# Optimization experiments

Measured on AMD Instinct MI355X. Metric: run time of the kernel, lower is better.

The kernel has to match this reference:

```python
import math
import jax
import jax.numpy as jnp
from jax import lax

D_MODEL = 1024
BATCH = 16
SEQ = 256
DEPTH = 2
DEC_BATCH = 2
DEC_SEQ = 2048
PAST_LEN = 256

F32 = jnp.float32
GRID_W = 64
BRANCH = D_MODEL // 4
MIX_WIDTH = 4 * BRANCH
EPS = 1e-6
ROPE_BASE = 10000.0
Q_BLOCK = 128
DA_HEADS = 4
DA_V = BRANCH // DA_HEADS
DA_QK = DA_V // 2
S5_CH = 16
S5_GROUPS = BRANCH // S5_CH
S5_STATE = 64
S5_DT_MIN = 1e-3
S5_DT_MAX = 1e-1
HG_HEADS = 4
HG_DK = BRANCH // HG_HEADS
HG_DV = BRANCH // HG_HEADS
HG_CHUNK = 64
MLA_HEADS = 4
MLA_NOPE = 64
MLA_ROPE = 32
MLA_V = BRANCH // MLA_HEADS
MLA_Q_RANK = 192
MLA_KV_RANK = 128

IN_SIZES = (
    DA_HEADS * 2 * DA_QK,
    DA_HEADS * 2 * DA_QK,
    DA_HEADS * DA_V,
    BRANCH,
    BRANCH,
    BRANCH,
    HG_HEADS * HG_DK,
    HG_HEADS * HG_DK,
    HG_HEADS * HG_DK,
    HG_HEADS * HG_DV,
    BRANCH,
    MLA_Q_RANK,
    MLA_KV_RANK,
    MLA_ROPE,
    BRANCH,
)
IN_WIDTH = sum(IN_SIZES)


def rms_norm(x):
    xf = x.astype(F32)
    return xf * lax.rsqrt(jnp.mean(xf * xf, axis=-1, keepdims=True) + EPS)


def split_columns(z):
    out, start = [], 0
    for n in IN_SIZES:
        out.append(z[..., start:start + n])
        start += n
    return out


def rope_2d(x, row, col):
    half = x.shape[-1] // 2
    nf = half // 2
    inv_freq = ROPE_BASE ** (-jnp.arange(nf, dtype=F32) / nf)
    bshape = (1, x.shape[1]) + (1,) * (x.ndim - 3) + (nf,)
    xf = x.astype(F32)

    def rot(xp, pos):
        ang = (pos.astype(F32)[:, None] * inv_freq).reshape(bshape)
        cos, sin = jnp.cos(ang), jnp.sin(ang)
        x1, x2 = xp[..., :nf], xp[..., nf:]
        return jnp.concatenate([x1 * cos - x2 * sin, x1 * sin + x2 * cos], axis=-1)

    return jnp.concatenate([rot(xf[..., :half], row), rot(xf[..., half:], col)], axis=-1).astype(x.dtype)


def over_query_blocks(fn, q):
    B, L = q.shape[:2]
    nb = L // Q_BLOCK
    qb = jnp.moveaxis(q.reshape((B, nb, Q_BLOCK) + q.shape[2:]), 1, 0)
    o = jnp.moveaxis(lax.map(fn, qb), 0, 1)
    return o.reshape((B, L) + o.shape[3:])


def blocked_attention(q, k, v, scale):
    def one(qb):
        s = jnp.einsum("bqhd,bkhd->bhqk", qb, k).astype(F32) * scale
        p = jax.nn.softmax(s, axis=-1).astype(v.dtype)
        return jnp.einsum("bhqk,bkhd->bqhd", p, v)
    return over_query_blocks(one, q)


def diff_attn_branch(q_in, k_in, v_in, gate, lam_vec, norm_g, lam_init, pos, ctx):
    B, L, _ = q_in.shape
    dt = q_in.dtype
    q = q_in.reshape(B, L, DA_HEADS, 2, DA_QK)
    k = k_in.reshape(B, L, DA_HEADS, 2, DA_QK)
    v = v_in.reshape(B, L, DA_HEADS, DA_V)
    if ctx is None:
        q_r, k_all, v_all = q, k, v
    else:
        ck, cv = ctx
        q_r = rope_2d(q, *pos)
        ck = ck.astype(dt).reshape(ck.shape[:3] + (2, DA_QK))
        k_all = jnp.concatenate([rope_2d(k, *pos), ck], axis=1)
        v_all = jnp.concatenate([v, cv.astype(dt)], axis=1)
    lv = lam_vec.astype(F32)
    lam = jnp.exp(jnp.sum(lv[0] * lv[1])) - jnp.exp(jnp.sum(lv[2] * lv[3])) + lam_init
    sm_scale = DA_QK ** -0.5

    def block(qb):
        s = jnp.einsum("bqhcd,bkhcd->bchqk", qb, k_all).astype(F32) * sm_scale
        p = jax.nn.softmax(s, axis=-1)
        a = (p[:, 0] - lam * p[:, 1]).astype(v_all.dtype)
        return jnp.einsum("bhqk,bkhd->bqhd", a, v_all)

    o = over_query_blocks(block, q_r)
    o = rms_norm(o) * norm_g.astype(F32) * (1.0 - lam_init)
    out = o.reshape(B, L, BRANCH) * jax.nn.silu(gate.astype(F32))
    return out.astype(dt), (k.reshape(B, L, DA_HEADS, 2 * DA_QK), v)


def s5_discretize(a_re, a_im, log_dt, b_re, b_im):
    a_re, a_im = a_re.astype(F32), a_im.astype(F32)
    step = jnp.exp(log_dt.astype(F32))[:, None]
    mag = jnp.exp(a_re * step)
    ab_re, ab_im = mag * jnp.cos(a_im * step), mag * jnp.sin(a_im * step)
    den = a_re * a_re + a_im * a_im
    f_re = ((ab_re - 1.0) * a_re + ab_im * a_im) / den
    f_im = (ab_im * a_re - (ab_re - 1.0) * a_im) / den
    b_re, b_im = b_re.astype(F32), b_im.astype(F32)
    bb_re = f_re[..., None] * b_re - f_im[..., None] * b_im
    bb_im = f_re[..., None] * b_im + f_im[..., None] * b_re
    return ab_re, ab_im, bb_re, bb_im


def s5_scan(u, ab_re, ab_im, bb_re, bb_im, h0, reverse):
    bu_re = jnp.einsum("gph,blgh->blgp", bb_re, u)
    bu_im = jnp.einsum("gph,blgh->blgp", bb_im, u)
    a_re = jnp.broadcast_to(ab_re, bu_re.shape)
    a_im = jnp.broadcast_to(ab_im, bu_re.shape)

    def combine(e1, e2):
        a1r, a1i, b1r, b1i = e1
        a2r, a2i, b2r, b2i = e2
        return (a2r * a1r - a2i * a1i, a2r * a1i + a2i * a1r,
                a2r * b1r - a2i * b1i + b2r, a2r * b1i + a2i * b1r + b2i)

    ar, ai, hr, hi = lax.associative_scan(combine, (a_re, a_im, bu_re, bu_im), axis=1, reverse=reverse)
    if h0 is not None:
        h0r, h0i = h0[0][:, None], h0[1][:, None]
        hr, hi = hr + ar * h0r - ai * h0i, hi + ar * h0i + ai * h0r
    return hr, hi


def s5_branch(u, gate, P, l, h0):
    B, L, _ = u.shape
    uf = u.astype(F32)
    ug = uf.reshape(B, L, S5_GROUPS, S5_CH)
    y = uf * P["s5_d"][l].astype(F32)
    finals = []
    for d in range(2):
        ab_re, ab_im, bb_re, bb_im = s5_discretize(P["s5_a_re"][l, d], P["s5_a_im"][l, d], P["s5_log_dt"][l, d],
                                                   P["s5_b_re"][l, d], P["s5_b_im"][l, d])
        init = None if h0 is None else (h0[:, d, ..., 0].astype(F32), h0[:, d, ..., 1].astype(F32))
        hr, hi = s5_scan(ug, ab_re, ab_im, bb_re, bb_im, init, reverse=(d == 1))
        c_re, c_im = P["s5_c_re"][l, d].astype(F32), P["s5_c_im"][l, d].astype(F32)
        y = y + (jnp.einsum("ghp,blgp->blgh", c_re, hr)
                 - jnp.einsum("ghp,blgp->blgh", c_im, hi)).reshape(B, L, BRANCH)
        if h0 is None:
            t = L - 1 if d == 0 else 0
            finals.append(jnp.stack([hr[:, t], hi[:, t]], axis=-1))
    glu = jax.nn.gelu(y) @ P["s5_w_glu"][l].astype(F32)
    out = glu[..., :BRANCH] * jax.nn.sigmoid(glu[..., BRANCH:]) * jax.nn.silu(gate.astype(F32))
    state = jnp.stack(finals, axis=1) if h0 is None else None
    return out.astype(u.dtype), state


def hgrn_chunkwise(q, k, v, g, s0):
    B, L, H, _ = q.shape
    n = L // HG_CHUNK

    def chunks(t):
        return jnp.moveaxis(t.reshape(B, n, HG_CHUNK, H, t.shape[-1]), 1, 0)

    causal = jnp.tril(jnp.ones((HG_CHUNK, HG_CHUNK), dtype=bool))[None, :, :, None, None]

    def step(S, inp):
        qc, kc, vc, gc = inp
        b = jnp.cumsum(gc, axis=1)
        decay = jnp.exp(jnp.where(causal, b[:, :, None] - b[:, None, :], -jnp.inf))
        scores = jnp.einsum("bthd,btshd,bshd->bhts", qc, decay, kc)
        o = (jnp.einsum("bhts,bshv->bthv", scores, vc)
             + jnp.einsum("bthd,bhdv->bthv", qc * jnp.exp(b), S))
        b_last = b[:, -1]
        S = S * jnp.exp(b_last)[..., None] + jnp.einsum("bshd,bshv->bhdv", kc * jnp.exp(b_last[:, None] - b), vc)
        return S, o

    S, o = lax.scan(step, s0, (chunks(q), chunks(k), chunks(v), chunks(g)))
    return jnp.moveaxis(o, 0, 1).reshape(B, L, H, v.shape[-1]), S


def hgrn_branch(q, ff, fb, iv, gate, lb_l, norm_g, s0):
    B, L, _ = q.shape
    shp = (B, L, HG_HEADS, HG_DK)
    qf = q.astype(F32).reshape(shp)
    vf = iv.astype(F32).reshape(B, L, HG_HEADS, HG_DV)
    o, finals = None, []
    for d, zf in enumerate((ff, fb)):
        lb = lb_l[d].reshape(HG_HEADS, HG_DK)
        z = zf.astype(F32).reshape(shp)
        log_f = jnp.log(lb + (1.0 - lb) * jax.nn.sigmoid(z))
        k = (1.0 - lb) * jax.nn.sigmoid(-z)
        init = jnp.zeros((B, HG_HEADS, HG_DK, HG_DV), F32) if s0 is None else s0[:, d].astype(F32)
        if d == 0:
            od, Sd = hgrn_chunkwise(qf, k, vf, log_f, init)
        else:
            od, Sd = hgrn_chunkwise(jnp.flip(qf, 1), jnp.flip(k, 1), jnp.flip(vf, 1), jnp.flip(log_f, 1), init)
            od = jnp.flip(od, 1)
        o = od if o is None else o + od
        finals.append(Sd)
    o = rms_norm(o) * norm_g.astype(F32)
    out = o.reshape(B, L, BRANCH) * jax.nn.silu(gate.astype(F32))
    state = jnp.stack(finals, axis=1) if s0 is None else None
    return out.astype(q.dtype), state


def mla_branch(cq, ckv, kr, gate, P, l, pos, ctx):
    B, L, _ = cq.shape
    dt = cq.dtype
    q = (rms_norm(cq) * P["mla_q_norm"][l].astype(F32)).astype(dt) @ P["mla_w_uq"][l]
    q = q.reshape(B, L, MLA_HEADS, MLA_NOPE + MLA_ROPE)
    ckv_n = (rms_norm(ckv) * P["mla_kv_norm"][l].astype(F32)).astype(dt)
    if ctx is None:
        ckv_all, kr_all = ckv_n, kr
    else:
        q = jnp.concatenate([q[..., :MLA_NOPE], rope_2d(q[..., MLA_NOPE:], *pos)], axis=-1)
        kr_lat = rope_2d(kr[:, :, None, :], *pos)[:, :, 0]
        ckv_all = jnp.concatenate([ckv_n, ctx[0].astype(dt)], axis=1)
        kr_all = jnp.concatenate([kr_lat, ctx[1].astype(dt)], axis=1)
    Lk = ckv_all.shape[1]
    kv = (ckv_all @ P["mla_w_ukv"][l]).reshape(B, Lk, MLA_HEADS, MLA_NOPE + MLA_V)
    k = jnp.concatenate([kv[..., :MLA_NOPE],
                         jnp.broadcast_to(kr_all[:, :, None, :], (B, Lk, MLA_HEADS, MLA_ROPE))], axis=-1)
    o = blocked_attention(q, k, kv[..., MLA_NOPE:], (MLA_NOPE + MLA_ROPE) ** -0.5)
    out = o.reshape(B, L, BRANCH).astype(F32) * jax.nn.silu(gate.astype(F32))
    return out.astype(dt), (ckv_n, kr)


def trunk_layer(x, mod, P, l, pos, ctx):
    dt = x.dtype
    shift, scale, gate = jnp.split(mod.astype(F32), 3, axis=-1)
    h = (rms_norm(x) * (1.0 + scale) + shift).astype(dt)
    (da_q, da_k, da_v, da_g, s5_u, s5_g, hg_q, hg_ff, hg_fb, hg_i, hg_g,
# ... rest of the reference not shown
```

## Files before the change

kernel.hip:

```cpp
#include <hip/hip_runtime.h>
#include <hip/hip_cooperative_groups.h>
#include <stdint.h>
#include <stdio.h>
namespace cg = cooperative_groups;

typedef unsigned short bf16_t;
using bf16x8 = __attribute__((ext_vector_type(8))) short;
using f32x4 = __attribute__((ext_vector_type(4))) float;
using f32x16 = __attribute__((ext_vector_type(16))) float;
#define DEV __device__ __forceinline__

constexpr int NTOK = 8192, NCTX = 4096, ZW = 3456, INW = 3424, KROWS = 8704;
constexpr int Z_DAQ = 0, Z_DAK = 256, Z_DAV = 512, Z_DAG = 768, Z_S5U = 1024, Z_S5G = 1280, Z_HGQ = 1536, Z_HGFF = 1792,
              Z_HGFB = 2048, Z_HGI = 2304, Z_HGG = 2560, Z_CQ = 2816, Z_CKV = 3008, Z_KR = 3136, Z_MLAG = 3168;
constexpr size_t O_YP = 0, O_DK = 8388608, O_DV = 10485760, O_S5 = 12582912, O_HG = 12713984, O_CKV = 13762560, O_KR = 14811136;
constexpr float EPS = 1e-6f;

constexpr size_t al256(size_t x) { return (x + 255) & ~(size_t)255; }
constexpr size_t WS_WIN = 0;
constexpr size_t WS_WOUT = WS_WIN + (size_t)2 * ZW * 1024 * 2;
constexpr size_t WS_WGLU = WS_WOUT + (size_t)2 * 1024 * 1024 * 2;
constexpr size_t WS_WUQ = WS_WGLU + (size_t)2 * 512 * 256 * 2;
constexpr size_t WS_WUKV = WS_WUQ + (size_t)2 * 384 * 192 * 2;
constexpr size_t WS_MODP = WS_WUKV + (size_t)2 * 512 * 128 * 2;
// ... 805 lines not shown
    float off = 0.f;
#pragma unroll
    for (int q = 0; q < 3; ++q) off += (q < rq) ? bq[d * HS + q * 16 + 15] : 0.f;
    __syncthreads();
    {
        float4* dst = (float4*)(bq + d * HS + rq * 16);
        dst[0] = make_float4(v[0] + off, v[1] + off, v[2] + off, v[3] + off);
        dst[1] = make_float4(v[4] + off, v[5] + off, v[6] + off, v[7] + off);
        dst[2] = make_float4(v[8] + off, v[9] + off, v[10] + off, v[11] + off);
        dst[3] = make_float4(v[12] + off, v[13] + off, v[14] + off, v[15] + off);
    }
    __syncthreads();
}
DEV void hga_block(const P& p, int l, int item, char* smem) {
    float* kk = (float*)smem;
    float* bq = kk + 64 * HS;
    float* vv = bq + 64 * HS;
    const int dir = item & 1, hd = (item >> 1) & 3, gc = item >> 3;
    const float* z = (const float*)(p.ws + WS_Z);
    const int tid = ltid();
    __syncthreads();
    {
        const int vq = (tid & 15) * 4, i0 = tid >> 4;
#pragma unroll
        for (int k = 0; k < 4; ++k) {
            int i = i0 + 16 * k;
            int tok = gc * 64 + (dir ? 63 - i : i);
            *(float4*)(vv + i * 64 + vq) = *(const float4*)(z + (size_t)tok * ZW + Z_HGI + hd * 64 + vq);
        }
    }
    hg_load(p, l, gc, hd, dir, nullptr, kk, bq, false);
    {
        const int d = tid & 63, rq = tid >> 6;
        const float bl = bq[d * HS + 63];
        float4* kp = (float4*)(kk + d * HS + rq * 16);
        const float4* bp = (const float4*)(bq + d * HS + rq * 16);
#pragma unroll
        for (int k = 0; k < 4; ++k) {
            float4 kv = kp[k], bv = bp[k];
            kv.x *= __expf(bl - bv.x); kv.y *= __expf(bl - bv.y); kv.z *= __expf(bl - bv.z); kv.w *= __expf(bl - bv.w);
            kp[k] = kv;
        }
    }
    __syncthreads();
    float* S = (float*)(p.ws + WS_HGS) + (size_t)item * 4096;
    float* Dd = (float*)(p.ws + WS_HGD) + (size_t)item * 64;
    if (tid < 64) Dd[tid] = __expf(bq[tid * HS + 63]);
    const int db = (tid >> 4) * 4, vb = (tid & 15) * 4;
    float acc[4][4];
#pragma unroll
    for (int a = 0; a < 4; ++a)
#pragma unroll
        for (int b = 0; b < 4; ++b) acc[a][b] = 0.f;
#pragma unroll 2
    for (int i = 0; i < 64; i += 4) {
        float4 kd[4], v4[4];
#pragma unroll
        for (int a = 0; a < 4; ++a) kd[a] = *(const float4*)(kk + (db + a) * HS + i);
#pragma unroll
        for (int ii = 0; ii < 4; ++ii) v4[ii] = *(const float4*)(vv + (i + ii) * 64 + vb);
#pragma unroll
        for (int a = 0; a < 4; ++a) {
            const float ka[4] = {kd[a].x, kd[a].y, kd[a].z, kd[a].w};
#pragma unroll
            for (int ii = 0; ii < 4; ++ii) {
                acc[a][0] += ka[ii] * v4[ii].x; acc[a][1] += ka[ii] * v4[ii].y; acc[a][2] += ka[ii] * v4[ii].z; acc[a][3] += ka[ii] * v4[ii].w;
            }
        }
    }
#pragma unroll
    for (int a = 0; a < 4; ++a) *(float4*)(S + (db + a) * 64 + vb) = make_float4(acc[a][0], acc[a][1], acc[a][2], acc[a][3]);
    __syncthreads();
}
DEV void hgc_block(const P& p, int l, int item) {
    const int chain = item >> 4, sl = item & 15;
    const int dir = chain & 1, hd = (chain >> 1) & 3, seq = chain >> 3;
    const int e = sl * 256 + ltid();
    const int nch = seq < 16 ? 4 : 32, gcb = seq < 16 ? seq * 4 : 64 + (seq - 16) * 32;
    const float* Sb = (const float*)(p.ws + WS_HGS);
    float* Sn = p.out + O_YP;
    const float* Db = (const float*)(p.ws + WS_HGD);
    float S = 0.f;
    if (seq >= 16) S = p.st_hg[(size_t)((((seq - 16) * 2 + l) * 2 + dir) * 4 + hd) * 4096 + e];
    for (int c0 = 0; c0 < nch; c0 += 4) {
        float dS[4], Dv[4];
        size_t its[4];
#pragma unroll
        for (int k = 0; k < 4; ++k) {
            int c = dir ? nch - 1 - (c0 + k) : c0 + k;
            its[k] = (size_t)((gcb + c) * 4 + hd) * 2 + dir;
            dS[k] = Sb[its[k] * 4096 + e];
            Dv[k] = Db[its[k] * 64 + (e >> 6)];
        }
#pragma unroll
        for (int k = 0; k < 4; ++k) {
            Sn[its[k] * 4096 + e] = S;
            S = S * Dv[k] + dS[k];
        }
    }
    if (seq < 16) p.out[O_HG + (size_t)(((seq * 2 + l) * 2 + dir) * 4 + hd) * 4096 + e] = S;
}
DEV void hgb_block(const P& p, int l, int item, char* smem) {
    float* qq = (float*)smem;
    float* kk = qq + 64 * HS;
    float* bq = kk + 64 * HS;
    float* sc = bq + 64 * HS;
    const int hd = item & 3, gc = item >> 2;
    const float* z = (const float*)(p.ws + WS_Z);
    const int tid = ltid();
    __syncthreads();
    const int tb = (tid >> 4) * 4, vb = (tid & 15) * 4;
    float o[4][4];
#pragma unroll
    for (int a = 0; a < 4; ++a)
#pragma unroll
        for (int b = 0; b < 4; ++b) o[a][b] = 0.f;
#pragma nounroll
    for (int dir = 0; dir < 2; ++dir) {
        hg_load(p, l, gc, hd, dir, qq, kk, bq, true);
        const float* Sin = (const float*)(p.out + O_YP) + (size_t)((gc * 4 + hd) * 2 + dir) * 4096;
        const int pvq = (tid & 15) * 4, pr0 = tid >> 4;
#define HG_PF(k_, pvk_, psk_)                                                                     \
        {                                                                                             \
            const int i_ = pr0 + 16 * (k_);                                                           \
            const int tok_ = gc * 64 + (dir ? 63 - i_ : i_);                                          \
            pvk_ = *(const float4*)(z + (size_t)tok_ * ZW + Z_HGI + hd * 64 + pvq);                   \
            psk_ = *(const float4*)(Sin + i_ * 64 + pvq);                                             \
        }
        float4 pv0, pv1, pv2, pv3, ps0, ps1, ps2, ps3;
        HG_PF(0, pv0, ps0) HG_PF(1, pv1, ps1) HG_PF(2, pv2, ps2) HG_PF(3, pv3, ps3)
        {
            const int ib = (tid >> 4) * 4, sbk = (tid & 15) * 4;
            float a[4][4];
#pragma unroll
            for (int x = 0; x < 4; ++x)
#pragma unroll
                for (int y = 0; y < 4; ++y) a[x][y] = 0.f;
            if (sbk < ib) {
#pragma unroll 2
                for (int d = 0; d < 64; ++d) {
                    const float4 qi = *(const float4*)(qq + d * HS + ib), bi = *(const float4*)(bq + d * HS + ib);
                    const float4 ks = *(const float4*)(kk + d * HS + sbk), bs = *(const float4*)(bq + d * HS + sbk);
                    const float br = bi.x;
                    const float qe[4] = {qi.x, qi.y * __expf(bi.y - br), qi.z * __expf(bi.z - br), qi.w * __expf(bi.w - br)};
                    const float kf[4] = {ks.x * __expf(br - bs.x), ks.y * __expf(br - bs.y), ks.z * __expf(br - bs.z), ks.w * __expf(br - bs.w)};
#pragma unroll
                    for (int x = 0; x < 4; ++x)
#pragma unroll
                        for (int y = 0; y < 4; ++y) a[x][y] += qe[x] * kf[y];
                }
            } else if (sbk == ib) {
#pragma unroll 2
                for (int d = 0; d < 64; ++d) {
                    const float4 qi = *(const float4*)(qq + d * HS + ib), bi = *(const float4*)(bq + d * HS + ib);
                    const float4 ks = *(const float4*)(kk + d * HS + sbk);
                    const float qx[4] = {qi.x, qi.y, qi.z, qi.w}, bx[4] = {bi.x, bi.y, bi.z, bi.w}, ky[4] = {ks.x, ks.y, ks.z, ks.w};
#pragma unroll
                    for (int x = 0; x < 4; ++x)
#pragma unroll
                        for (int y = 0; y < 4; ++y)
                            if (y <= x) a[x][y] += qx[x] * ky[y] * __expf(bx[x] - bx[y]);
                }
            }
#pragma unroll
            for (int y = 0; y < 4; ++y) *(float4*)(sc + (sbk + y) * HS + ib) = make_float4(a[0][y], a[1][y], a[2][y], a[3][y]);
        }
        __syncthreads();
        float* vt_ = kk;
        float* st_ = bq;
        *(float4*)(vt_ + (pr0 + 0) * 64 + pvq) = pv0; *(float4*)(vt_ + (pr0 + 16) * 64 + pvq) = pv1;
        *(float4*)(vt_ + (pr0 + 32) * 64 + pvq) = pv2; *(float4*)(vt_ + (pr0 + 48) * 64 + pvq) = pv3;
        {
            const int d = tid & 63, rq = tid >> 6;
            float4* qp = (float4*)(qq + d * HS + rq * 16);
            const float4* bp = (const float4*)(bq + d * HS + rq * 16);
#pragma unroll
            for (int k = 0; k < 4; ++k) {
                float4 qv = qp[k], bv = bp[k];
                qv.x *= __expf(bv.x); qv.y *= __expf(bv.y); qv.z *= __expf(bv.z); qv.w *= __expf(bv.w);
                qp[k] = qv;
            }
        }
        __syncthreads();
        *(float4*)(st_ + (pr0 + 0) * 64 + pvq) = ps0; *(float4*)(st_ + (pr0 + 16) * 64 + pvq) = ps1;
        *(float4*)(st_ + (pr0 + 32) * 64 + pvq) = ps2; *(float4*)(st_ + (pr0 + 48) * 64 + pvq) = ps3;
        __syncthreads();
        const int i0 = dir ? 60 - tb : tb;
#pragma unroll 4
        for (int s = 0; s < 64; ++s) {
            const float4 v4 = *(const float4*)(vt_ + s * 64 + vb);
            const float4 s4 = *(const float4*)(st_ + s * 64 + vb);
            const float4 w4 = *(const float4*)(sc + s * HS + i0);
            const float4 q4 = *(const float4*)(qq + s * HS + i0);
            const float w[4] = {dir ? w4.w : w4.x, dir ? w4.z : w4.y, dir ? w4.y : w4.z, dir ? w4.x : w4.w};
            const float qe[4] = {dir ? q4.w : q4.x, dir ? q4.z : q4.y, dir ? q4.y : q4.z, dir ? q4.x : q4.w};
#pragma unroll
            for (int x = 0; x < 4; ++x) {
                o[x][0] += w[x] * v4.x + qe[x] * s4.x;
                o[x][1] += w[x] * v4.y + qe[x] * s4.y;
                o[x][2] += w[x] * v4.z + qe[x] * s4.z;
                o[x][3] += w[x] * v4.w + qe[x] * s4.w;
            }
        }
        __syncthreads();
    }
    bf16_t* mixed = (bf16_t*)(p.out + 4194304);
    const float4 g4 = *(const float4*)(p.hg_norm + l * 64 + vb);
#pragma unroll
    for (int x = 0; x < 4; ++x) {
        float ss = o[x][0] * o[x][0] + o[x][1] * o[x][1] + o[x][2] * o[x][2] + o[x][3] * o[x][3];
        ss += __shfl_xor(ss, 1); ss += __shfl_xor(ss, 2); ss += __shfl_xor(ss, 4); ss += __shfl_xor(ss, 8);
        float rstd = rsqrtf(ss * (1.f / 64.f) + EPS);
        int tok = gc * 64 + tb + x;
        float4 gt = *(const float4*)(z + (size_t)tok * ZW + Z_HGG + hd * 64 + vb);
        float y0 = o[x][0] * rstd * g4.x * siluf(gt.x), y1 = o[x][1] * rstd * g4.y * siluf(gt.y);
        float y2 = o[x][2] * rstd * g4.z * siluf(gt.z), y3 = o[x][3] * rstd * g4.w * siluf(gt.w);
        *(uint2*)(mixed + (size_t)tok * 1024 + 512 + hd * 64 + vb) = make_uint2(pack2(y0, y1), pack2(y2, y3));
    }
}

constexpr float ATT_THR = 5.0f;
template <int NC, int NDS>
DEV void attn_block(const float* __restrict__ qsrc, int qstride, const bf16_t* __restrict__ kbase, int kstride, const bf16_t* __restrict__ vt,
                    int Lk, const float* __restrict__ tab, bool rope, int t0, float qscale, float lam, float post,
                    const float* __restrict__ norm_g, const float* __restrict__ gate, bf16_t* __restrict__ outp, char* smem,
                    const bf16_t* __restrict__ krope) {
    constexpr int KW = NC * NDS * 16;
    constexpr int KP = KW + 8;
    constexpr int RC = KW / 8;
    constexpr int NKC = (64 * RC) / 256;
    constexpr int KS_STAGE = 64 * KP;
    constexpr int VS_STAGE = 64 * 72;
    bf16_t* Ks = (bf16_t*)smem;
    bf16_t* Vs = Ks + 2 * KS_STAGE;
    const int tid = ltid(), lane = tid & 63, wave = tid >> 6, r = lane & 31, hh = lane >> 5;
    __syncthreads();
    bf16x8 qf[NC][NDS];
    {
        const float* qs = qsrc + (size_t)(wave * 32 + r) * qstride;
#pragma unroll
        for (int c = 0; c < NC; ++c)
#pragma unroll
            for (int ds = 0; ds < NDS; ++ds) {
                const float* s = qs + (c * NDS + ds) * 16 + 8 * hh;
                float4 a = *(const float4*)s, b = *(const float4*)(s + 4);
                float x[8] = {a.x, a.y, a.z, a.w, b.x, b.y, b.z, b.w};
                if (ds >= NDS - 2) {
                    float px[8];
#pragma unroll
                    for (int j = 0; j < 8; ++j) px[j] = __shfl_xor(x[j], 32);
                    if (rope) {
                        int t = t0 + wave * 32 + r;
                        int pos = (ds == NDS - 2) ? (t >> 6) : (t & 63);
#pragma unroll
                        for (int j = 0; j < 8; ++j) {
                            float cs = tab[(pos * 8 + j) * 2], sn = tab[(pos * 8 + j) * 2 + 1];
                            x[j] = hh == 0 ? x[j] * cs - px[j] * sn : px[j] * sn + x[j] * cs;
                        }
                    }
                }
                union { bf16x8 v; uint32_t u[4]; } pk;
#pragma unroll
                for (int j = 0; j < 4; ++j) pk.u[j] = pack2(x[2 * j] * qscale, x[2 * j + 1] * qscale);
                qf[c][ds] = pk.v;
            }
    }
    f32x16 O[NC][2];
    float m[NC], ls[NC];
#pragma unroll
    for (int c = 0; c < NC; ++c) {
        m[c] = -1e30f; ls[c] = 0.f;
#pragma unroll
        for (int e = 0; e < 16; ++e) { O[c][0][e] = 0.f; O[c][1][e] = 0.f; }
    }
    uint4 rk[NKC], rv[2];
    const int vrow = tid >> 3, vcc = tid & 7;
#define ATT_GLOAD(key0_)                                                                                                         \
    {                                                                                                                            \
        _Pragma("unroll") for (int i = 0; i < NKC; ++i) {                                                                        \
            int c = tid + 256 * i;                                                                                               \
            const int cc_ = c % RC, row_ = (key0_) + c / RC;                                                                     \
            rk[i] = (RC <= 8 || cc_ < 8) ? *(const uint4*)(kbase + (size_t)row_ * kstride + cc_ * 8)                            \
                                         : *(const uint4*)(krope + (size_t)row_ * 32 + (cc_ - 8) * 8);                          \
        }                                                                                                                        \
        _Pragma("unroll") for (int i = 0; i < 2; ++i) rv[i] = *(const uint4*)(vt + (size_t)(vrow + 32 * i) * Lk + (key0_) + vcc * 8); \
    }
#define ATT_SWRITE(buf_)                                                                                                         \
    {                                                                                                                            \
        _Pragma("unroll") for (int i = 0; i < NKC; ++i) {                                                                        \
            int c = tid + 256 * i;                                                                                               \
            *(uint4*)(Ks + (buf_) * KS_STAGE + (c / RC) * KP + (c % RC) * 8) = rk[i];                                            \
        }                                                                                                                        \
        _Pragma("unroll") for (int i = 0; i < 2; ++i) *(uint4*)(Vs + (buf_) * VS_STAGE + (vrow + 32 * i) * 72 + vcc * 8) = rv[i]; \
    }
    ATT_GLOAD(0)
    ATT_SWRITE(0)
    __syncthreads();
    const int nt = Lk >> 6;
    for (int kt = 0; kt < nt; ++kt) {
        const int cur = kt & 1;
        if (kt + 1 < nt) ATT_GLOAD((kt + 1) * 64)
        const bf16_t* Kc = Ks + cur * KS_STAGE + r * KP + 8 * hh;
        const bf16_t* Vc = Vs + cur * VS_STAGE + r * 72 + 4 * hh;
#pragma unroll
        for (int sub = 0; sub < 2; ++sub) {
            bf16x8 vf[2][2];
#pragma unroll
            for (int dvb = 0; dvb < 2; ++dvb)
#pragma unroll
                for (int s = 0; s < 2; ++s) {
                    const bf16_t* vp = Vc + dvb * 32 * 72 + sub * 32 + 16 * s;
                    uint2 lo = *(const uint2*)vp, hi = *(const uint2*)(vp + 8);
                    union { bf16x8 v; uint32_t u[4]; } pk;
                    pk.u[0] = lo.x; pk.u[1] = lo.y; pk.u[2] = hi.x; pk.u[3] = hi.y;
                    vf[dvb][s] = pk.v;
                }
#pragma unroll
            for (int c = 0; c < NC; ++c) {
                f32x16 S;
#pragma unroll
                for (int e = 0; e < 16; ++e) S[e] = 0.f;
#pragma unroll
                for (int ds = 0; ds < NDS; ++ds) {
                    bf16x8 kf = *(const bf16x8*)(Kc + sub * 32 * KP + (c * NDS + ds) * 16);
                    S = __builtin_amdgcn_mfma_f32_32x32x16_bf16(kf, qf[c][ds], S, 0, 0, 0);
                }
                float mx = S[0];
#pragma unroll
                for (int e = 1; e < 16; ++e) mx = fmaxf(mx, S[e]);
                {
                    const auto sw = __builtin_amdgcn_permlane32_swap(__float_as_uint(mx), __float_as_uint(mx), false, false);
                    mx = fmaxf(__uint_as_float(sw[0]), __uint_as_float(sw[1]));
                }
                if (__builtin_amdgcn_ballot_w64(mx - m[c] > ATT_THR) != 0ull) {
                    const float mn = fmaxf(m[c], mx);
                    const float alpha = __builtin_amdgcn_exp2f(m[c] - mn);
                    m[c] = mn;
                    ls[c] *= alpha;
#pragma unroll
                    for (int e = 0; e < 16; ++e) { O[c][0][e] *= alpha; O[c][1][e] *= alpha; }
                }
                const float mcur = m[c];
                float rs = 0.f;
#pragma unroll
                for (int e = 0; e < 16; ++e) { S[e] = __builtin_amdgcn_exp2f(S[e] - mcur); rs += S[e]; }
                ls[c] += rs;
#pragma unroll
                for (int s = 0; s < 2; ++s) {
                    union { bf16x8 v; uint32_t u[4]; } pk;
#pragma unroll
                    for (int j = 0; j < 4; ++j) pk.u[j] = pack2(S[8 * s + 2 * j], S[8 * s + 2 * j + 1]);
                    O[c][0] = __builtin_amdgcn_mfma_f32_32x32x16_bf16(vf[0][s], pk.v, O[c][0], 0, 0, 0);
                    O[c][1] = __builtin_amdgcn_mfma_f32_32x32x16_bf16(vf[1][s], pk.v, O[c][1], 0, 0, 0);
                }
            }
        }
        if (kt + 1 < nt) ATT_SWRITE(cur ^ 1)
        __syncthreads();
    }
    float inv[NC];
#pragma unroll
    for (int c = 0; c < NC; ++c) { float lt = ls[c] + __shfl_xor(ls[c], 32); inv[c] = 1.f / lt; }
    float o[2][16];
    float ss = 0.f;
#pragma unroll
    for (int dvb = 0; dvb < 2; ++dvb)
#pragma unroll
        for (int e = 0; e < 16; ++e) {
            float v = O[0][dvb][e] * inv[0];
            if constexpr (NC == 2) v -= lam * O[1][dvb][e] * inv[1];
            o[dvb][e] = v;
            ss += v * v;
        }
    float rstd = 1.f;
    if constexpr (NC == 2) {
        ss += __shfl_xor(ss, 32);
        rstd = rsqrtf(ss * (1.f / 64.f) + EPS) * post;
    }
    const int qrow = wave * 32 + r;
#pragma unroll
    for (int dvb = 0; dvb < 2; ++dvb)
#pragma unroll
        for (int g4 = 0; g4 < 4; ++g4) {
            int dv = dvb * 32 + 8 * g4 + 4 * hh;
            float4 gt = *(const float4*)(gate + (size_t)qrow * ZW + dv);
            float y0 = o[dvb][4 * g4 + 0] * rstd * siluf(gt.x), y1 = o[dvb][4 * g4 + 1] * rstd * siluf(gt.y);
            float y2 = o[dvb][4 * g4 + 2] * rstd * siluf(gt.z), y3 = o[dvb][4 * g4 + 3] * rstd * siluf(gt.w);
            if constexpr (NC == 2) {
                float4 ng = *(const float4*)(norm_g + dv);
                y0 *= ng.x; y1 *= ng.y; y2 *= ng.z; y3 *= ng.w;
            }
            *(uint2*)(outp + (size_t)qrow * 1024 + dv) = make_uint2(pack2(y0, y1), pack2(y2, y3));
        }
}

DEV void attn_item(const P& p, int l, int kind, int seq, int hd, int qb, char* smem) {
    const float* z = (const float*)(p.ws + WS_Z);
    const float* tab = (const float*)(p.ws + WS_ROPE);
    const float* lamp = (const float*)(p.ws + WS_LAM);
    bf16_t* mixed = (bf16_t*)(p.out + 4194304);
    const int tq0 = seq_tok0(seq) + qb * 128, kr0 = seq_kr0(seq), lk = seq_lk(seq);
    const bool rope = seq >= 16;
    const float LOG2E = 1.4426950408889634f;
    if (kind == 0) {
        attn_block<2, 2>(z + (size_t)tq0 * ZW + Z_DAQ + hd * 64, ZW, (const bf16_t*)(p.ws + WS_KD) + (size_t)kr0 * 256 + hd * 64, 256,
                         (const bf16_t*)(p.ws + WS_VDT) + seq_vt0(seq) + (size_t)hd * 64 * lk, lk, tab, rope, qb * 128,
                         0.17677669529663687f * LOG2E, lamp[l], 1.f - lamp[2 + l], p.da_norm + l * 64,
                         z + (size_t)tq0 * ZW + Z_DAG + hd * 64, mixed + (size_t)tq0 * 1024 + hd * 64, smem, nullptr);
    } else {
        attn_block<1, 6>((const float*)(p.ws + WS_QRAW) + (size_t)tq0 * 384 + hd * 96, 384, (const bf16_t*)(p.ws + WS_KMLA) + (size_t)kr0 * 384 + hd * 96, 384,
                         (const bf16_t*)(p.ws + WS_VMT) + seq_vt0(seq) + (size_t)hd * 64 * lk, lk, tab, rope, qb * 128,
                         0.10206207261596575f * LOG2E, 0.f, 1.f, nullptr,
                         z + (size_t)tq0 * ZW + Z_MLAG + hd * 64, mixed + (size_t)tq0 * 1024 + 768 + hd * 64, smem,
                         (const bf16_t*)(p.ws + WS_KROPE) + (size_t)kr0 * 32);
    }
}

#define XB_TMO      128
#define XB_XCNT(j)  (256  + 64 * (j))
#define XB_XSUB(j)  (1280 + 64 * (j))
#define XB_XGEN(j)  (2304 + 64 * (j))
#define XB_TOP      3328
#define XB_TOPGEN   3392
#define XCD_BAR_WORDS 3456
#define XB_SPIN_CAP (1u << 20)
#define LAS __attribute__((address_space(3)))
DEV unsigned xb_ld(unsigned* p) { return __hip_atomic_load(p, __ATOMIC_RELAXED, __HIP_MEMORY_SCOPE_AGENT); }
DEV unsigned xb_add(unsigned* p, unsigned v) { return __hip_atomic_fetch_add(p, v, __ATOMIC_RELAXED, __HIP_MEMORY_SCOPE_AGENT); }
DEV unsigned xb_xcc_id() { return (unsigned)__builtin_amdgcn_s_getreg((3 << 11) | 20) & 0xFu; }
#define XB_SPIN(cond, bar) do { unsigned _sp = 0; while (cond) { __builtin_amdgcn_s_sleep(1); \
    if ((++_sp & 255u) == 0u) { if (xb_ld(&(bar)[XB_TMO])) break; if (_sp > XB_SPIN_CAP) { atomicAdd(&(bar)[XB_TMO], 1u); break; } } } } while (0)
struct XcdBarrier { unsigned* bar; unsigned x; volatile LAS unsigned* st; };
DEV XcdBarrier xcd_barrier_post(unsigned* bar, volatile LAS unsigned* st) {
    XcdBarrier b; b.bar = bar; b.x = xb_xcc_id(); b.st = st;
    if (threadIdx.x == 0) (void)xb_add(&bar[XB_XCNT(b.x)], 1u);
    return b;
}
DEV void xcd_barrier_complete(unsigned* bar, unsigned x, unsigned& nloc, unsigned& nx) {
    const unsigned G = gridDim.x * gridDim.y * gridDim.z;
    unsigned sum, cnt, mine, sp = 0u;
    for (;;) {
        sum = 0u; cnt = 0u; mine = 0u;
#pragma unroll
        for (unsigned j = 0; j < 16; ++j) { const unsigned c = xb_ld(&bar[XB_XCNT(j)]); sum += c; cnt += (c > 0u) ? 1u : 0u; mine = (j == x) ? c : mine; }
        if (sum == G) break;
        __builtin_amdgcn_s_sleep(1);
        if ((++sp & 255u) == 0u) { if (xb_ld(&bar[XB_TMO])) break; if (sp > XB_SPIN_CAP) { atomicAdd(&bar[XB_TMO], 1u); break; } }
    }
    nloc = mine > 0u ? mine : 1u; nx = cnt > 0u ? cnt : 1u;
}
DEV void xcd_barrier(const XcdBarrier& b) {
    asm volatile("s_waitcnt vmcnt(0)" ::: "memory");
    __syncthreads();
    if (threadIdx.x == 0) {
        unsigned* bar = b.bar;
        __builtin_amdgcn_s_waitcnt(0);
        unsigned nloc = b.st[0], nx = b.st[1];
        if (nloc == 0u) { xcd_barrier_complete(bar, b.x, nloc, nx); b.st[0] = nloc; b.st[1] = nx; }
        const unsigned old = xb_add(&bar[XB_XSUB(b.x)], 1u);
        const unsigned gen = old / nloc;
        if (old + 1u == (gen + 1u) * nloc) {
            __builtin_amdgcn_fence(__ATOMIC_RELEASE, "agent");
            asm volatile("s_waitcnt vmcnt(0)" ::: "memory");
            const unsigned og = xb_add(&bar[XB_TOP], 1u);
            const unsigned tg = og / nx;
            if (og + 1u == (tg + 1u) * nx) xb_add(&bar[XB_TOPGEN], 1u);
            else XB_SPIN(xb_ld(&bar[XB_TOPGEN]) == tg, bar);
            __builtin_amdgcn_fence(__ATOMIC_ACQUIRE, "agent");
            xb_add(&bar[XB_XGEN(b.x)], 1u);
            asm volatile("s_waitcnt vmcnt(0)" ::: "memory");
        } else {
            XB_SPIN(xb_ld(&bar[XB_XGEN(b.x)]) == gen, bar);
            __builtin_amdgcn_fence(__ATOMIC_ACQUIRE, "agent");
            asm volatile("s_waitcnt vmcnt(0)" ::: "memory");
        }
    }
    __syncthreads();
}

DEV int sub_start(int bid, int off, int G) { int r = (bid - off) % G; return r < 0 ? r + G : r; }
__global__ void __launch_bounds__(256, 2) fwd_megakernel(P p) {
    extern __shared__ __attribute__((aligned(16))) char smem[];
    cg::grid_group grid = cg::this_grid();
    const int G = gridDim.x, bid = blockIdx.x;
    if (p.out == nullptr) grid.sync();
    volatile LAS unsigned* xst = (volatile LAS unsigned*)(smem + SMEM_WORK);
    if (threadIdx.x == 0) { xst[0] = 0u; xst[1] = 0u; xst[2] = 0u; xst[3] = 0u; }
    __syncthreads();
    const XcdBarrier xb = xcd_barrier_post((unsigned*)(p.ws + WS_BAR), xst);

    phase0(p, smem, 0);
    xcd_barrier(xb);
    phase0(p, smem, 1);
    for (int j = bid; j < ZW / 64; j += G) bias_block(p, j, smem);
    for (int e = bid * 256 + ltid(); e < 2 * 3 * 3072; e += G * 256) {
        const int j = e % 3072, lc = e / 3072;
        ((float*)(p.ws + WS_MODS))[e] = mod_val((const float*)(p.ws + WS_MODP), lc / 3, lc % 3, j);
    }
    phase_rownorm(p, 0, 0);
    xcd_barrier(xb);
    for (int rep = 0; rep < REP_SYNC; ++rep) xcd_barrier(xb);
#pragma nounroll
    for (int l = 0; l < 2; ++l) {
        for (int rep = 0; rep < REP_P1; ++rep) {
        {
            const bf16_t* A = (const bf16_t*)(p.ws + WS_H);
            const bf16_t* Bt = (const bf16_t*)(p.ws + WS_WIN) + (size_t)l * ZW * 1024;
            for (int t = bid; t < 64 * 27; t += G) gemm_tile<EPI_INPROJ>(p, l, A, 1024, Bt, 1024, 1024, (t & 63) * 128, (t >> 6) * 128, smem);
        }
        xcd_barrier(xb);
        }
        for (int rep = 0; rep < REP_X1; ++rep) {
        {
            constexpr int N_PREP = 408, N_HGA = 1024, N_S5A = 1024;
            for (int rr = 0; rr < REP_PREP; ++rr)
            for (int j = sub_start(bid, 0, G); j < N_PREP; j += G) prep_chunk(p, l, j, smem);
            for (int rr = 0; rr < REP_HGA; ++rr)
            for (int j = sub_start(bid, N_PREP, G); j < N_HGA; j += G) hga_block(p, l, j, smem);
            __syncthreads();
            for (int rr = 0; rr < REP_S5A; ++rr)
            for (int j = sub_start(bid, N_PREP + N_HGA, G); j < N_S5A; j += G) { const int wave = ltid() >> 6; s5a_wave(p, l, j * 4 + wave, smem + wave * 4096); }
        }
        xcd_barrier(xb);
        }
        for (int rep = 0; rep < REP_X2; ++rep) {
        {
            const bf16_t* cqn = (const bf16_t*)(p.ws + WS_CQN);
            const bf16_t* ckvn = (const bf16_t*)(p.ws + WS_CKVN);
            const bf16_t* WuqT = (const bf16_t*)(p.ws + WS_WUQ) + (size_t)l * 384 * 192;
            const bf16_t* WukvT = (const bf16_t*)(p.ws + WS_WUKV) + (size_t)l * 512 * 128;
            constexpr int N_UQ = 64 * 3, N_UKV = 68 * 4, N_HGC = 144 * 16;
            for (int j = sub_start(bid, 0, G); j < N_UQ; j += G) gemm_tile<EPI_UQ>(p, l, cqn, 192, WuqT, 192, 192, (j / 3) * 128, (j % 3) * 128, smem);
            for (int j = sub_start(bid, N_UQ, G); j < N_UKV; j += G) gemm_tile<EPI_UKV>(p, l, ckvn, 128, WukvT, 128, 128, (j >> 2) * 128, (j & 3) * 128, smem);
            for (int j = sub_start(bid, N_UQ + N_UKV, G); j < N_HGC; j += G) hgc_block(p, l, j);
        }
        xcd_barrier(xb);
        }
        for (int rep = 0; rep < REP_X3; ++rep) {
        {
            constexpr int N_AH = 256, N_HGB = 512, N_S5B = 512, N_AL = 256;
            for (int rr = 0; rr < REP_AH; ++rr)
            for (int j = sub_start(bid, 0, G); j < N_AH; j += G) {
                int kind = j & 1, hd = (j >> 1) & 3, sq = (j >> 3) & 1, qb = j >> 4;
                attn_item(p, l, kind, 16 + sq, hd, qb, smem);
            }
            for (int rr = 0; rr < REP_HGB; ++rr)
            for (int j = sub_start(bid, N_AH, G); j < N_HGB; j += G) hgb_block(p, l, j, smem);
            __syncthreads();
            if (G == 512) {
                const int b = bid & 255, e = b >> 1;
                const bool up = bid >= 256;
                int it0 = -1, it1 = -1;
                if ((b & 1) == 0) { if (up) it0 = 4 * e; }
                else if (!up) it0 = 4 * e + 1;
                else { it0 = 4 * e + 2; it1 = 4 * e + 3; }
                const int wave = ltid() >> 6;
                if (it0 >= 0) s5b_wave(p, l, it0 * 4 + wave, smem + wave * S5B_LDS);
                if (it1 >= 0) s5b_wave(p, l, it1 * 4 + wave, smem + wave * S5B_LDS);
            } else {
                for (int j = sub_start(bid, N_AH + N_HGB, G); j < N_S5B; j += G) { const int wave = ltid() >> 6; s5b_wave(p, l, j * 4 + wave, smem + wave * S5B_LDS); }
            }
            for (int j = sub_start(bid, N_AH + N_HGB + N_S5B, G); j < N_AL; j += G) {
                int kind = j & 1, hd = (j >> 1) & 3, qb = (j >> 3) & 1, sq = j >> 4;
                attn_item(p, l, kind, sq, hd, qb, smem);
            }
        }
        xcd_barrier(xb);
        }
        for (int rep = 0; rep < REP_X4; ++rep) {
        {
            const bf16_t* gy = (const bf16_t*)(p.ws + WS_GY);
            const bf16_t* WgluT = (const bf16_t*)(p.ws + WS_WGLU) + (size_t)l * 512 * 256;
            for (int t = bid; t < 64 * 4; t += G) gemm_tile<EPI_GLU>(p, l, gy, 256, WgluT, 256, 256, (t & 63) * 128, (t >> 6) * 128, smem);
        }
        xcd_barrier(xb);
        }
        for (int rep = 0; rep < REP_P3; ++rep) {
        {
            const bf16_t* A = (const bf16_t*)(p.out + 4194304);
            const bf16_t* Bt = (const bf16_t*)(p.ws + WS_WOUT) + (size_t)l * 1024 * 1024;
            for (int t = bid; t < 64 * 8; t += G) gemm_tile<EPI_OUT>(p, l, A, 1024, Bt, 1024, 1024, (t & 63) * 128, (t >> 6) * 128, smem);
        }
        xcd_barrier(xb);
        }
    }
    phase_rownorm(p, 1, 1);
}

extern "C" void kernel_launch(void* const* d_in, const int* in_sizes, int n_in, void* d_out, int out_size, void* d_ws, size_t ws_size,
                              hipStream_t stream) {
    static int grid_blocks = 0;
    if (grid_blocks == 0) {
        int dev = 0, cus = 0, per_cu = 0;
        hipGetDevice(&dev);
        hipDeviceGetAttribute(&cus, hipDeviceAttributeMultiprocessorCount, dev);
        hipFuncSetAttribute((const void*)fwd_megakernel, hipFuncAttributeMaxDynamicSharedMemorySize, SMEM_BYTES);
        hipOccupancyMaxActiveBlocksPerMultiprocessor(&per_cu, (const void*)fwd_megakernel, 256, SMEM_BYTES);
        if (per_cu < 1) per_cu = 1;
        if (per_cu > 2) per_cu = 2;
        grid_blocks = cus * per_cu;
        if (ws_size < WS_END || n_in != 32) { fprintf(stderr, "kernel_launch: unexpected ws_size %zu / n_in %d\n", ws_size, n_in); }
    }
    if (hipMemsetAsync((char*)d_ws + WS_BAR, 0, 16384, stream) != hipSuccess) fprintf(stderr, "memset of barrier words failed\n");
    P p{};
    const float** f = (const float**)&p;
    for (int i = 0; i < 32; ++i) f[i] = (const float*)d_in[i];
    p.out = (float*)d_out;
    p.ws = (char*)d_ws;
    void* args[] = {&p};
    hipError_t e = hipLaunchCooperativeKernel((const void*)fwd_megakernel, dim3(grid_blocks), dim3(256), args, SMEM_BYTES, stream);
    if (e != hipSuccess) fprintf(stderr, "cooperative launch failed: %s (grid %d)\n", hipGetErrorString(e), grid_blocks);
}
```

Baseline: 1.126 ms.

## Software-pipeline attention QK MFMAs and simplify S5 backward work distribution

Flattens the attention inner loops over sub-tile and component into one step loop and issues the next step's QK MFMAs before the current step's softmax and PV MFMAs, using a double-buffered score register. The aim is to overlap matrix-core work with the exp/max vector work. It also drops the special 512-block S5 backward assignment in favour of the generic strided loop wrapped in a REP_S5B repeat. That changes load balance in that phase and depends on a REP_S5B macro that is not defined in the visible code.

```diff
diff --git a/kernel.hip b/kernel.hip
--- a/kernel.hip
+++ b/kernel.hip
@@ -1131,59 +1131,66 @@
         if (kt + 1 < nt) ATT_GLOAD((kt + 1) * 64)
         const bf16_t* Kc = Ks + cur * KS_STAGE + r * KP + 8 * hh;
         const bf16_t* Vc = Vs + cur * VS_STAGE + r * 72 + 4 * hh;
-#pragma unroll
-        for (int sub = 0; sub < 2; ++sub) {
-            bf16x8 vf[2][2];
-#pragma unroll
-            for (int dvb = 0; dvb < 2; ++dvb)
-#pragma unroll
-                for (int s = 0; s < 2; ++s) {
-                    const bf16_t* vp = Vc + dvb * 32 * 72 + sub * 32 + 16 * s;
-                    uint2 lo = *(const uint2*)vp, hi = *(const uint2*)(vp + 8);
-                    union { bf16x8 v; uint32_t u[4]; } pk;
-                    pk.u[0] = lo.x; pk.u[1] = lo.y; pk.u[2] = hi.x; pk.u[3] = hi.y;
-                    vf[dvb][s] = pk.v;
-                }
-#pragma unroll
-            for (int c = 0; c < NC; ++c) {
-                f32x16 S;
-#pragma unroll
-                for (int e = 0; e < 16; ++e) S[e] = 0.f;
-#pragma unroll
-                for (int ds = 0; ds < NDS; ++ds) {
-                    bf16x8 kf = *(const bf16x8*)(Kc + sub * 32 * KP + (c * NDS + ds) * 16);
-                    S = __builtin_amdgcn_mfma_f32_32x32x16_bf16(kf, qf[c][ds], S, 0, 0, 0);
-                }
-                float mx = S[0];
-#pragma unroll
-                for (int e = 1; e < 16; ++e) mx = fmaxf(mx, S[e]);
-                {
-                    const auto sw = __builtin_amdgcn_permlane32_swap(__float_as_uint(mx), __float_as_uint(mx), false, false);
-                    mx = fmaxf(__uint_as_float(sw[0]), __uint_as_float(sw[1]));
-                }
-                if (__builtin_amdgcn_ballot_w64(mx - m[c] > ATT_THR) != 0ull) {
-                    const float mn = fmaxf(m[c], mx);
-                    const float alpha = __builtin_amdgcn_exp2f(m[c] - mn);
-                    m[c] = mn;
-                    ls[c] *= alpha;
-#pragma unroll
-                    for (int e = 0; e < 16; ++e) { O[c][0][e] *= alpha; O[c][1][e] *= alpha; }
-                }
-                const float mcur = m[c];
-                float rs = 0.f;
-#pragma unroll
-                for (int e = 0; e < 16; ++e) { S[e] = __builtin_amdgcn_exp2f(S[e] - mcur); rs += S[e]; }
-                ls[c] += rs;
-#pragma unroll
-                for (int s = 0; s < 2; ++s) {
-                    union { bf16x8 v; uint32_t u[4]; } pk;
-#pragma unroll
-                    for (int j = 0; j < 4; ++j) pk.u[j] = pack2(S[8 * s + 2 * j], S[8 * s + 2 * j + 1]);
-                    O[c][0] = __builtin_amdgcn_mfma_f32_32x32x16_bf16(vf[0][s], pk.v, O[c][0], 0, 0, 0);
-                    O[c][1] = __builtin_amdgcn_mfma_f32_32x32x16_bf16(vf[1][s], pk.v, O[c][1], 0, 0, 0);
-                }
-            }
-        }
+        constexpr int NSTEP = 2 * NC;
+        f32x16 Sb[2];
+        bf16x8 vf[2][2];
+#define ATT_QK(step_, dst_)                                                                                          \
+        {                                                                                                            \
+            const int sub_ = (step_) / NC, c_ = (step_) % NC;                                                        \
+            _Pragma("unroll") for (int e = 0; e < 16; ++e) dst_[e] = 0.f;                                            \
+            _Pragma("unroll") for (int ds = 0; ds < NDS; ++ds) {                                                     \
+                bf16x8 kf = *(const bf16x8*)(Kc + sub_ * 32 * KP + (c_ * NDS + ds) * 16);                            \
+                dst_ = __builtin_amdgcn_mfma_f32_32x32x16_bf16(kf, qf[c_][ds], dst_, 0, 0, 0);                       \
+            }                                                                                                        \
+        }
+        ATT_QK(0, Sb[0])
+#pragma unroll
+        for (int step = 0; step < NSTEP; ++step) {
+            const int sub = step / NC, c = step % NC;
+            if (step + 1 < NSTEP) ATT_QK(step + 1, Sb[(step + 1) & 1])
+            if (c == 0) {
+#pragma unroll
+                for (int dvb = 0; dvb < 2; ++dvb)
+#pragma unroll
+                    for (int s = 0; s < 2; ++s) {
+                        const bf16_t* vp = Vc + dvb * 32 * 72 + sub * 32 + 16 * s;
+                        uint2 lo = *(const uint2*)vp, hi = *(const uint2*)(vp + 8);
+                        union { bf16x8 v; uint32_t u[4]; } pk;
+                        pk.u[0] = lo.x; pk.u[1] = lo.y; pk.u[2] = hi.x; pk.u[3] = hi.y;
+                        vf[dvb][s] = pk.v;
+                    }
+            }
+            f32x16 S = Sb[step & 1];
+            float mx = S[0];
+#pragma unroll
+            for (int e = 1; e < 16; ++e) mx = fmaxf(mx, S[e]);
+            {
+                const auto sw = __builtin_amdgcn_permlane32_swap(__float_as_uint(mx), __float_as_uint(mx), false, false);
+                mx = fmaxf(__uint_as_float(sw[0]), __uint_as_float(sw[1]));
+            }
+            if (__builtin_amdgcn_ballot_w64(mx - m[c] > ATT_THR) != 0ull) {
+                const float mn = fmaxf(m[c], mx);
+                const float alpha = __builtin_amdgcn_exp2f(m[c] - mn);
+                m[c] = mn;
+                ls[c] *= alpha;
+#pragma unroll
+                for (int e = 0; e < 16; ++e) { O[c][0][e] *= alpha; O[c][1][e] *= alpha; }
+            }
+            const float mcur = m[c];
+            float rs = 0.f;
+#pragma unroll
+            for (int e = 0; e < 16; ++e) { S[e] = __builtin_amdgcn_exp2f(S[e] - mcur); rs += S[e]; }
+            ls[c] += rs;
+#pragma unroll
+            for (int s = 0; s < 2; ++s) {
+                union { bf16x8 v; uint32_t u[4]; } pk;
+#pragma unroll
+                for (int j = 0; j < 4; ++j) pk.u[j] = pack2(S[8 * s + 2 * j], S[8 * s + 2 * j + 1]);
+                O[c][0] = __builtin_amdgcn_mfma_f32_32x32x16_bf16(vf[0][s], pk.v, O[c][0], 0, 0, 0);
+                O[c][1] = __builtin_amdgcn_mfma_f32_32x32x16_bf16(vf[1][s], pk.v, O[c][1], 0, 0, 0);
+            }
+        }
+#undef ATT_QK
         if (kt + 1 < nt) ATT_SWRITE(cur ^ 1)
         __syncthreads();
     }
@@ -1376,19 +1383,8 @@
             for (int rr = 0; rr < REP_HGB; ++rr)
             for (int j = sub_start(bid, N_AH, G); j < N_HGB; j += G) hgb_block(p, l, j, smem);
             __syncthreads();
-            if (G == 512) {
-                const int b = bid & 255, e = b >> 1;
-                const bool up = bid >= 256;
-                int it0 = -1, it1 = -1;
-                if ((b & 1) == 0) { if (up) it0 = 4 * e; }
-                else if (!up) it0 = 4 * e + 1;
-                else { it0 = 4 * e + 2; it1 = 4 * e + 3; }
-                const int wave = ltid() >> 6;
-                if (it0 >= 0) s5b_wave(p, l, it0 * 4 + wave, smem + wave * S5B_LDS);
-                if (it1 >= 0) s5b_wave(p, l, it1 * 4 + wave, smem + wave * S5B_LDS);
-            } else {
-                for (int j = sub_start(bid, N_AH + N_HGB, G); j < N_S5B; j += G) { const int wave = ltid() >> 6; s5b_wave(p, l, j * 4 + wave, smem + wave * S5B_LDS); }
-            }
+            for (int rr = 0; rr < REP_S5B; ++rr)
+            for (int j = sub_start(bid, N_AH + N_HGB, G); j < N_S5B; j += G) { const int wave = ltid() >> 6; s5b_wave(p, l, j * 4 + wave, smem + wave * S5B_LDS); }
             for (int j = sub_start(bid, N_AH + N_HGB + N_S5B, G); j < N_AL; j += G) {
                 int kind = j & 1, hd = (j >> 1) & 3, qb = (j >> 3) & 1, sq = j >> 4;
                 attn_item(p, l, kind, sq, hd, qb, smem);
```

Measured after the change: 1.120 ms. No clear change (-0.5%).
